# Optimization experiments

Measured on AMD Instinct MI355X. Metric: run time of the kernel, lower is better.

## Reference

```python
import math
import jax
import jax.numpy as jnp
from jax import lax

D_MODEL = 1024
BATCH = 16
SEQ = 256
DEPTH = 4
DEC_BATCH = 8
DEC_SEQ = 2048
PAST_LEN = 512

GRID_W = 64
N_MIXERS = 3
N_LAYERS_A = (DEPTH + 2) // N_MIXERS
N_LAYERS_B = (DEPTH + 1) // N_MIXERS
N_LAYERS_C = DEPTH // N_MIXERS
D_FF = 4 * D_MODEL
N_MOD = 6
EPS = 1e-6
ROPE_THETA = 10000.0
Q_BLOCK = 128
H_A = 8
DK_A = 128
DV_A = 128
WK_A = H_A * DK_A
WV_A = H_A * DV_A
CONV_K = 3
CHUNK = 64
H_B = 8
Q_LORA = 384
KV_LORA = 256
NOPE_B = 128
ROPE_B = 64
V_B = 128
H_C = 8
KVH_C = 2
HD_C = 128


def rms_norm(x, g):
    xf = x.astype(jnp.float32)
    y = xf * lax.rsqrt(jnp.mean(xf * xf, axis=-1, keepdims=True) + EPS)
    return (y * g.astype(jnp.float32)).astype(x.dtype)


def l2_norm(x):
    xf = x.astype(jnp.float32)
    return (xf * lax.rsqrt(jnp.sum(xf * xf, axis=-1, keepdims=True) + EPS)).astype(x.dtype)


def adaln(cond, w_mod, b_mod):
    m = jax.nn.silu(cond) @ w_mod + b_mod
    return jnp.split(m[:, None, :], N_MOD, axis=-1)


def modulated_norm(x, g, shift, scale):
    return rms_norm(x, g) * (1 + scale) + shift


def sq_relu_mlp(h, w_in, w_out):
    return jnp.square(jax.nn.relu(h @ w_in)) @ w_out


def grid_positions(rows):
    row = jnp.repeat(jnp.arange(rows, dtype=jnp.float32), GRID_W)
    col = jnp.tile(jnp.arange(GRID_W, dtype=jnp.float32), rows)
    return row, col


def rope_1d(x, pos):
    half = x.shape[-1] // 2
    freqs = ROPE_THETA ** (-jnp.arange(half, dtype=jnp.float32) / half)
    ang = pos[:, None] * freqs[None, :]
    cos = jnp.cos(ang)[None, :, None, :]
    sin = jnp.sin(ang)[None, :, None, :]
    x1 = x[..., :half].astype(jnp.float32)
    x2 = x[..., half:].astype(jnp.float32)
    return jnp.concatenate([x1 * cos - x2 * sin, x1 * sin + x2 * cos], axis=-1).astype(x.dtype)


def axial_rope(x, row_pos, col_pos):
    half = x.shape[-1] // 2
    return jnp.concatenate([rope_1d(x[..., :half], row_pos), rope_1d(x[..., half:], col_pos)], axis=-1)


def block_attention(q, k, v):
    b, sq, h, dk = q.shape
    hk, dv = k.shape[2], v.shape[-1]
    grp = h // hk
    scale = dk ** -0.5
    qb = jnp.moveaxis(q.reshape(b, sq // Q_BLOCK, Q_BLOCK, hk, grp, dk), 1, 0)

    def one_block(q_blk):
        s = jnp.einsum('bqkgd,bskd->bkgqs', q_blk, k, preferred_element_type=jnp.float32) * scale
        p = jax.nn.softmax(s, axis=-1).astype(v.dtype)
        return jnp.einsum('bkgqs,bskd->bqkgd', p, v)

    o = lax.map(one_block, qb)
    return jnp.moveaxis(o, 0, 1).reshape(b, sq, h, dv)


def centred_depthwise_conv(x, w):
    pad = (CONV_K - 1) // 2
    return lax.conv_general_dilated(x, w[:, None, :].astype(x.dtype), window_strides=(1,),
                                    padding=[(pad, pad)], dimension_numbers=('NWC', 'WIO', 'NWC'),
                                    feature_group_count=x.shape[-1])


def gated_delta_chunked(q, k, v, g, beta, s0):
    f32 = jnp.float32
    b, n_tok, h, _ = q.shape
    dv = v.shape[-1]
    n = n_tok // CHUNK

    def chunks(t):
        t = t.astype(f32).reshape((b, n, CHUNK, h) + t.shape[3:])
        return jnp.moveaxis(t, 3, 1)

    qc, kc, vc, gc, bc = map(chunks, (q, k, v, g, beta))
    gcum = jnp.cumsum(gc, axis=-1)
    idx = jnp.arange(CHUNK)
    incl = idx[:, None] >= idx[None, :]
    strict = idx[:, None] > idx[None, :]
    decay = jnp.exp(jnp.where(incl, gcum[..., :, None] - gcum[..., None, :], -jnp.inf))
    kb = kc * bc[..., None]
    a_mat = jnp.where(strict, jnp.einsum('bhncd,bhnmd->bhncm', kb, kc) * decay, 0.0)
    lower = a_mat + jnp.eye(CHUNK, dtype=f32)
    rhs = jnp.concatenate([vc * bc[..., None], kb * jnp.exp(gcum)[..., None]], axis=-1)
    sol = lax.linalg.triangular_solve(lower, rhs, left_side=True, lower=True, unit_diagonal=True)
    u, w = sol[..., :dv], sol[..., dv:]
    qk = jnp.einsum('bhncd,bhnmd->bhncm', qc, kc) * decay
    q_dec = qc * jnp.exp(gcum)[..., None]
    k_dec = kc * jnp.exp(gcum[..., -1:] - gcum)[..., None]
    g_tot = jnp.exp(gcum[..., -1])
    xs = tuple(jnp.moveaxis(t, 2, 0) for t in (u, w, qk, q_dec, k_dec, g_tot))

    def step(state, xs_i):
        u_i, w_i, qk_i, qd_i, kd_i, gt_i = xs_i
        v_new = u_i - jnp.einsum('bhcd,bhde->bhce', w_i, state)
        o_i = jnp.einsum('bhcd,bhde->bhce', qd_i, state) + jnp.einsum('bhcm,bhme->bhce', qk_i, v_new)
        state = state * gt_i[..., None, None] + jnp.einsum('bhcd,bhce->bhde', kd_i, v_new)
        return state, o_i

    s_fin, o = lax.scan(step, s0.astype(f32), xs)
    o = jnp.transpose(o, (1, 0, 3, 2, 4)).reshape(b, n_tok, h, dv)
    return o.astype(v.dtype), s_fin


def gdn_mixer(h, p, s0_fwd, s0_bwd):
    w_in, conv_w, a_log, dt_bias, out_norm, w_out = p
    b, s, _ = h.shape
    proj = h @ w_in
    n_qkv = 2 * WK_A + WV_A
    qkv = jax.nn.silu(centred_depthwise_conv(proj[..., :n_qkv], conv_w))
    z = proj[..., n_qkv:n_qkv + WV_A]
    gb = proj[..., n_qkv + WV_A:].astype(jnp.float32).reshape(b, s, 2, 2, H_A)
    q = l2_norm(qkv[..., :WK_A].reshape(b, s, H_A, DK_A)) * (DK_A ** -0.5)
    k = l2_norm(qkv[..., WK_A:2 * WK_A].reshape(b, s, H_A, DK_A))
    v = qkv[..., 2 * WK_A:].reshape(b, s, H_A, DV_A)
    g = -jnp.exp(a_log.astype(jnp.float32)) * jax.nn.softplus(gb[:, :, 0] + dt_bias.astype(jnp.float32))
    beta = jax.nn.sigmoid(gb[:, :, 1])
    o_f, s_f = gated_delta_chunked(q, k, v, g[:, :, 0], beta[:, :, 0], s0_fwd)
    rev = lambda t: jnp.flip(t, axis=1)
    o_b, s_b = gated_delta_chunked(rev(q), rev(k), rev(v), rev(g[:, :, 1]), rev(beta[:, :, 1]), s0_bwd)
    o = rms_norm(o_f + rev(o_b), out_norm) * jax.nn.silu(z).reshape(b, s, H_A, DV_A)
    return o.reshape(b, s, WV_A) @ w_out, s_f, s_b


def mla_project(h, p):
    w_down, q_lat_g, kv_lat_g, w_uq, w_ukv, qn_nope, qn_rope, kn_nope, kn_rope, w_out = p
    b, s, _ = h.shape
    proj = h @ w_down
    cq = rms_norm(proj[..., :Q_LORA], q_lat_g)
    ckv = rms_norm(proj[..., Q_LORA:Q_LORA + KV_LORA], kv_lat_g)
    k_rope = rms_norm(proj[..., Q_LORA + KV_LORA:], kn_rope)
    q = (cq @ w_uq).reshape(b, s, H_B, NOPE_B + ROPE_B)
    return rms_norm(q[..., :NOPE_B], qn_nope), rms_norm(q[..., NOPE_B:], qn_rope), ckv, k_rope


def mla_keys_values(ckv, k_rope, p):
    w_ukv, kn_nope = p[4], p[7]
    b, s, _ = ckv.shape
    kv = (ckv @ w_ukv).reshape(b, s, H_B, NOPE_B + V_B)
    k_nope = rms_norm(kv[..., :NOPE_B], kn_nope)
    k_rope_h = jnp.broadcast_to(k_rope[:, :, None, :], (b, s, H_B, ROPE_B))
    return jnp.concatenate([k_nope, k_rope_h], axis=-1), kv[..., NOPE_B:]


def mla_context(h, p):
    b, s, _ = h.shape
    q_nope, q_rope, ckv, k_rope = mla_project(h, p)
    k, v = mla_keys_values(ckv, k_rope, p)
    o = block_attention(jnp.concatenate([q_nope, q_rope], axis=-1), k, v)
    return o.reshape(b, s, H_B * V_B) @ p[9], ckv, k_rope


def mla_latent(h, ckv_ctx, krope_ctx, row_pos, col_pos, p):
    b, s, _ = h.shape
    q_nope, q_rope, ckv, k_rope = mla_project(h, p)
    q_rope = axial_rope(q_rope, row_pos, col_pos)
    k_rope = axial_rope(k_rope[:, :, None, :], row_pos, col_pos)[:, :, 0]
    k_lat, v_lat = mla_keys_values(ckv, k_rope, p)
    k_ctx, v_ctx = mla_keys_values(ckv_ctx, krope_ctx, p)
    o = block_attention(jnp.concatenate([q_nope, q_rope], axis=-1),
                        jnp.concatenate([k_ctx, k_lat], axis=1), jnp.concatenate([v_ctx, v_lat], axis=1))
    return o.reshape(b, s, H_B * V_B) @ p[9]


def gqa_project(h, p):
    w_in, q_g, k_g, _ = p
    b, s, _ = h.shape
    proj = h @ w_in
    q = rms_norm(proj[..., :H_C * HD_C].reshape(b, s, H_C, HD_C), q_g)
    k = rms_norm(proj[..., H_C * HD_C:(H_C + KVH_C) * HD_C].reshape(b, s, KVH_C, HD_C), k_g)
    v = proj[..., (H_C + KVH_C) * HD_C:].reshape(b, s, KVH_C, HD_C)
    return q, k, v


def gqa_context(h, p):
    b, s, _ = h.shape
    q, k, v = gqa_project(h, p)
    o = block_attention(q, k, v)
    return o.reshape(b, s, H_C * HD_C) @ p[3], k, v


def gqa_latent(h, k_ctx, v_ctx, row_pos, col_pos, p):
    b, s, _ = h.shape
    q, k, v = gqa_project(h, p)
    q = axial_rope(q, row_pos, col_pos)
    k = axial_rope(k, row_pos, col_pos)
    o = block_attention(q, jnp.concatenate([k_ctx, k], axis=1), jnp.concatenate([v_ctx, v], axis=1))
    return o.reshape(b, s, H_C * HD_C) @ p[3]


def setup_inputs(seed: int = 0) -> dict:
    key = jax.random.key(seed)
    keys = iter(jax.random.split(key, 64))
    f32 = jnp.float32
    d = D_MODEL

    def normal(shape, scale):
        return scale * jax.random.normal(next(keys), shape, f32)

    def gain(shape):
        return 1.0 + 0.05 * jax.random.normal(next(keys), shape, f32)

    a_log = jnp.log(jax.random.uniform(next(keys), (N_LAYERS_A, 2, H_A), f32, 1.0, 16.0))
    dt = jnp.exp(jax.random.uniform(next(keys), (N_LAYERS_A, 2, H_A), f32, math.log(1e-3), math.log(1e-1)))
    dt_bias = dt + jnp.log(-jnp.expm1(-dt))
    return {
        'x_prompt': normal((BATCH, SEQ, d), 1.0),
        'x_sample': normal((DEC_BATCH, DEC_SEQ, d), 1.0),
        'state_gdn_fwd': normal((DEC_BATCH, N_LAYERS_A, H_A, DK_A, DV_A), 0.2),
        'state_gdn_bwd': normal((DEC_BATCH, N_LAYERS_A, H_A, DK_A, DV_A), 0.2),
        'cache_mla_ckv': normal((DEC_BATCH, N_LAYERS_B, PAST_LEN, KV_LORA), 1.0),
        'cache_mla_krope': normal((DEC_BATCH, N_LAYERS_B, PAST_LEN, ROPE_B), 1.0),
        'cache_gqa_k': normal((DEC_BATCH, N_LAYERS_C, PAST_LEN, KVH_C, HD_C), 1.0),
        'cache_gqa_v': normal((DEC_BATCH, N_LAYERS_C, PAST_LEN, KVH_C, HD_C), 1.0),
        'c': normal((DEC_BATCH, d), 1.0),
        'c_ctx': normal((d,), 1.0),
        'norm_mix': gain((DEPTH, d)),
        'norm_mlp': gain((DEPTH, d)),
# ... rest of the reference not shown
```

## Files before the change

kernel.hip:

```cpp
#include <hip/hip_runtime.h>
#include <hip/hip_cooperative_groups.h>
#include <cstdio>
namespace cg = cooperative_groups;

typedef unsigned short u16;
typedef __attribute__((ext_vector_type(8))) short bf16x8;
typedef __attribute__((ext_vector_type(4))) short bf16x4;
typedef __attribute__((ext_vector_type(4))) float f32x4;
typedef __attribute__((ext_vector_type(4))) unsigned u32x4;
typedef __attribute__((ext_vector_type(2))) unsigned u32x2;

#define DI __device__ __forceinline__

constexpr int NTOK = 20480;
constexpr int NPROMPT = 4096;
constexpr float EPS = 1e-6f;

constexpr size_t WS_MODS = 0;
constexpr size_t MODS_BYTES = 4ull * 9 * 6144 * 4;
constexpr size_t WS_BAR = 917504;
constexpr size_t WS_ROPE = 1048576;
constexpr size_t WS_WMIX = 1114112;
constexpr size_t WS_WMLP = 14090240;
constexpr size_t WS_HBUF = 30867456;
constexpr size_t WS_OBUF = 72810496;
constexpr size_t WS_R    = 114753536;
constexpr size_t R_ABUF = 0;
constexpr size_t R_PROJ = 0;
constexpr size_t R_VBUF = 167772160;
constexpr size_t R_TBUF = 209715200;
constexpr size_t R_GBUF = 251658240;
constexpr size_t R_GCB  = 254279680;
constexpr size_t R_BETA = 255590400;
constexpr size_t R_DPROJ = 0;
constexpr size_t R_Q    = 0;
constexpr size_t R_CQ   = 62914560;
constexpr size_t R_CKV  = 78643200;
constexpr size_t R_KM   = 91226112;
constexpr size_t R_VTM  = 166723584;
constexpr size_t R_KG   = 41943040;
constexpr size_t R_VTG  = 54525952;
constexpr size_t WM_IN = 0;
constexpr size_t WM_OUT = 4325376;
constexpr size_t WM_UQ = 5373952;
constexpr size_t WM_UKV = 5963776;
constexpr size_t O_SF = 20971520, O_SB = 25165824, O_CKV = 29360128, O_KR = 30408704, O_GK = 30670848, O_GV = 31719424;

struct P {
  const float* in[36];
  float* out;
  char* ws;
};

typedef __attribute__((ext_vector_type(2))) float f32x2_t;
typedef __attribute__((ext_vector_type(2))) __bf16 bf16x2_t;
DI u16 f2bf(float x) { return __builtin_bit_cast(u16, (__bf16)x); }
DI float bf2f(u16 h) { return __uint_as_float(((unsigned)h) << 16); }
DI unsigned pack2(float a, float b) { f32x2_t v; v[0] = a; v[1] = b; return __builtin_bit_cast(unsigned, __builtin_convertvector(v, bf16x2_t)); }
DI float bflo(unsigned w) { return __uint_as_float(w << 16); }
DI float bfhi(unsigned w) { return __uint_as_float(w & 0xffff0000u); }
DI f32x4 mma(bf16x8 a, bf16x8 b, f32x4 c) { return __builtin_amdgcn_mfma_f32_16x16x32_bf16(a, b, c, 0, 0, 0); }
DI bf16x8 pack8(f32x4 a, f32x4 b) {
  u32x4 p; p[0] = pack2(a[0], a[1]); p[1] = pack2(a[2], a[3]); p[2] = pack2(b[0], b[1]); p[3] = pack2(b[2], b[3]);
  return __builtin_bit_cast(bf16x8, p);
}
DI bf16x8 ld8(const u16* p) { return *(const bf16x8*)p; }
DI bf16x8 ld44(const u16* p0, const u16* p1) {
  u32x2 a = *(const u32x2*)p0; u32x2 b = *(const u32x2*)p1;
  u32x4 r; r[0] = a[0]; r[1] = a[1]; r[2] = b[0]; r[3] = b[1];
  return __builtin_bit_cast(bf16x8, r);
}
DI void st4bf(u16* p, float a, float b, float c, float d) { u32x2 v; v[0] = pack2(a, b); v[1] = pack2(c, d); *(u32x2*)p = v; }
DI float wave_sum(float v) {
  v += __shfl_xor(v, 1); v += __shfl_xor(v, 2); v += __shfl_xor(v, 4); v += __shfl_xor(v, 8); v += __shfl_xor(v, 16); v += __shfl_xor(v, 32);
  return v;
}
DI float sum_g(float v) { v += __shfl_xor(v, 16); v += __shfl_xor(v, 32); return v; }
DI int opaque_tid() { int t = threadIdx.x; asm volatile("" : "+v"(t)); return t; }
DI int opaque_bid() { int t = __builtin_amdgcn_readfirstlane((int)blockIdx.x); asm volatile("" : "+s"(t)); return t; }
DI char* opaque_ptr(char* q) {
  unsigned lo = __builtin_amdgcn_readfirstlane((unsigned)(size_t)q), hi = __builtin_amdgcn_readfirstlane((unsigned)((size_t)q >> 32));
  asm volatile("" : "+s"(lo), "+s"(hi));
  typedef __attribute__((address_space(1))) char gchar_t;
  return (char*)(gchar_t*)(((size_t)hi << 32) | (size_t)lo);
}
template <class T> DI T* as_global(T* q) { typedef __attribute__((address_space(1))) T gT; return (T*)(gT*)q; }
#define GIN(i) as_global(p.in[i])
#define GOUT as_global(p.out)
DI int cond_of(int t) { return t < NPROMPT ? 0 : 1 + ((t - NPROMPT) >> 11); }
DI int kvrow_of_tok(int t) { return t < NPROMPT ? t : NPROMPT + ((t - NPROMPT) >> 11) * 2560 + 512 + ((t - NPROMPT) & 2047); }

template <int NI, class Epi>
DI void gemm_tile(const u16* __restrict__ A, int lda, const u16* __restrict__ Bt, int ldb, int K, int m0, int n0, u16* smem, Epi& epi) {
  constexpr int MI = 16 / NI;
  constexpr int WN = 8 / NI;
  const int tid = opaque_tid(), lane = tid & 63, wid = tid >> 6, l15 = lane & 15, g = lane >> 4;
  const int wm = wid / WN, wn = wid % WN;
  u16* sA = smem; u16* sB = smem + 128 * 64;
  f32x4 acc[MI][NI];
#pragma unroll
  for (int mi = 0; mi < MI; ++mi)
#pragma unroll
    for (int ni = 0; ni < NI; ++ni) { acc[mi][ni][0] = 0.f; acc[mi][ni][1] = 0.f; acc[mi][ni][2] = 0.f; acc[mi][ni][3] = 0.f; }
  const int lrow = tid >> 3, lkc = (tid & 7) * 8;
  const int wofs = lrow * 64 + (((tid & 7) ^ ((lrow >> 1) & 7)) * 8);
  const int rsw = (l15 >> 1) & 7;
  const int rofs0 = l15 * 64 + ((g ^ rsw) * 8), rofs1 = l15 * 64 + (((4 + g) ^ rsw) * 8);
  const u16* pa = A + (size_t)(m0 + lrow) * lda + lkc;
  const u16* pb = Bt + (size_t)(n0 + lrow) * ldb + lkc;
  u32x4 ra[2][4], rb[2][4];
  const int nk = K >> 6;
#pragma unroll
  for (int i = 0; i < 4; ++i) { ra[0][i] = *(const u32x4*)(pa + (size_t)i * 32 * lda); rb[0][i] = *(const u32x4*)(pb + (size_t)i * 32 * ldb); }
#pragma unroll
  for (int i = 0; i < 4; ++i) { ra[1][i] = *(const u32x4*)(pa + (size_t)i * 32 * lda + 64); rb[1][i] = *(const u32x4*)(pb + (size_t)i * 32 * ldb + 64); }
  for (int kt = 0; kt < nk; kt += 2) {
// ... 350 lines not shown
#pragma unroll
      for (int qi = 0; qi < 2; ++qi)
#pragma unroll
        for (int kj = 0; kj < 4; ++kj) { st[qi][kj][0] = 0.f; st[qi][kj][1] = 0.f; st[qi][kj][2] = 0.f; st[qi][kj][3] = 0.f; }
#pragma unroll
      for (int ks = 0; ks < KS; ++ks) {
#pragma unroll
        for (int kj = 0; kj < 4; ++kj) {
          const int kc = ks * 4 + g;
          const int kpos = (CPR == 16) ? (kc ^ l15) : ((kc & ~7) | ((kc & 7) ^ ((l15 >> 1) & 7)));
          const bf16x8 ka = ld8(sK + (kj * 16 + l15) * KSTR + kpos * 8);
          __builtin_amdgcn_s_setprio(1);
          st[0][kj] = mma(ka, qf[0][ks], st[0][kj]);
          st[1][kj] = mma(ka, qf[1][ks], st[1][kj]);
          __builtin_amdgcn_s_setprio(0);
        }
        __builtin_amdgcn_sched_barrier(0);
      }
      bf16x8 pf[2][2];
#pragma unroll
      for (int qi = 0; qi < 2; ++qi) {
        float mx = -1e30f;
#pragma unroll
        for (int kj = 0; kj < 4; ++kj)
#pragma unroll
          for (int r = 0; r < 4; ++r) mx = fmaxf(mx, st[qi][kj][r]);
        mx = fmaxf(mx, __shfl_xor(mx, 16)); mx = fmaxf(mx, __shfl_xor(mx, 32));
        const float mnew = fmaxf(mrun[qi], mx);
        const float alpha = __builtin_amdgcn_exp2f((mrun[qi] - mnew) * sc);
        mrun[qi] = mnew;
        float ps = 0.f;
        const float mneg = -mnew * sc;
#pragma unroll
        for (int kj = 0; kj < 4; ++kj)
#pragma unroll
          for (int r = 0; r < 4; ++r) { const float pv = __builtin_amdgcn_exp2f(fmaf(st[qi][kj][r], sc, mneg)); st[qi][kj][r] = pv; ps += pv; }
        lrun[qi] = lrun[qi] * alpha + ps;
#pragma unroll
        for (int dj = 0; dj < 8; ++dj) { ot[qi][dj][0] *= alpha; ot[qi][dj][1] *= alpha; ot[qi][dj][2] *= alpha; ot[qi][dj][3] *= alpha; }
        pf[qi][0] = pack8(st[qi][0], st[qi][1]);
        pf[qi][1] = pack8(st[qi][2], st[qi][3]);
        __builtin_amdgcn_sched_barrier(0);
      }
      if (more) {
#pragma unroll
        for (int i = 0; i < 4; ++i) rv[i] = *(const u32x4*)(Vtp + (size_t)i * 32 * kvlen + toffV);
      }
      __builtin_amdgcn_sched_barrier(0);
#pragma unroll
      for (int kk = 0; kk < 2; ++kk)
#pragma unroll
        for (int dj = 0; dj < 8; ++dj) {
          const bf16x8 va = ld8(sV + (dj * 16 + l15) * 64 + (((kk * 4 + g) ^ ((l15 >> 1) & 7)) * 8));
          __builtin_amdgcn_s_setprio(1);
          ot[0][dj] = mma(va, pf[0][kk], ot[0][dj]);
          ot[1][dj] = mma(va, pf[1][kk], ot[1][dj]);
          __builtin_amdgcn_s_setprio(0);
          if ((dj & 3) == 3) __builtin_amdgcn_sched_barrier(0);
        }
    }
#pragma unroll
    for (int qi = 0; qi < 2; ++qi) {
      const float inv = 1.f / sum_g(lrun[qi]);
      u16* dst = obuf + (size_t)(qrow0 + qi * 16 + l15) * 1024 + h * 128 + g * 4;
#pragma unroll
      for (int dj = 0; dj < 8; ++dj) st4bf(dst + dj * 16, ot[qi][dj][0] * inv, ot[qi][dj][1] * inv, ot[qi][dj][2] * inv, ot[qi][dj][3] * inv);
    }
  }
}

DI void gdn_chunk_phase(const P& p, int j, char* smem_raw) {
  const int bid = opaque_bid();
  char* const ws = opaque_ptr(as_global(p.ws));
  u16* sK = (u16*)smem_raw;
  float* sA = (float*)(smem_raw + 17408);
  float* sG = (float*)(smem_raw + 17408 + 32768);
  float* sBt = sG + 128;
  const int tid = opaque_tid(), lane = tid & 63, wid = tid >> 6, l15 = lane & 15, g = lane >> 4;
  const u16* proj = (const u16*)(ws + WS_R + R_PROJ);
  u16* qn = (u16*)(ws + WS_HBUF); u16* kn = (u16*)(ws + WS_OBUF); u16* vb = (u16*)(ws + WS_R + R_VBUF);
  u16* Tbuf = (u16*)(ws + WS_R + R_TBUF);
  const float* gbuf = (const float*)(ws + WS_R + R_GBUF);
  float* gcb = (float*)(ws + WS_R + R_GCB); float* betab = (float*)(ws + WS_R + R_BETA);
  const float* conv = GIN(17) + (size_t)j * 3 * 3072;
  const float* a_log = GIN(18) + j * 16; const float* dt_bias = GIN(19) + j * 16;
  for (int unit = bid; unit < 2560; unit += gridDim.x) {
    const int cgi = unit >> 3, h = unit & 7;
    int c, nch; if (cgi < 64) { c = cgi & 3; nch = 4; } else { c = (cgi - 64) & 31; nch = 32; }
    const int t0 = cgi * 64;
    const bool has_prev = c > 0, has_next = c < nch - 1;
    __syncthreads();
    {
      const int r = tid >> 4, cc = (tid & 15) * 8;
#pragma unroll
      for (int part = 0; part < 3; ++part) {
        const int ch = part * 1024 + h * 128 + cc;
        float w0[8], w1[8], w2[8];
#pragma unroll
        for (int e = 0; e < 8; ++e) { w0[e] = conv[ch + e]; w1[e] = conv[3072 + ch + e]; w2[e] = conv[6144 + ch + e]; }
        u16* dstb = part == 0 ? qn : (part == 1 ? kn : vb);
        for (int it = 0; it < 4; ++it) {
          const int i = it * 16 + r, t = t0 + i;
          const u16* src = proj + (size_t)t * 4096 + ch;
          const u32x4 xc = *(const u32x4*)src;
          u32x4 xp = {0u, 0u, 0u, 0u}, xn = {0u, 0u, 0u, 0u};
          if (i > 0 || has_prev) xp = *(const u32x4*)(src - 4096);
          if (i < 63 || has_next) xn = *(const u32x4*)(src + 4096);
          float y[8];
#pragma unroll
          for (int e = 0; e < 4; ++e) {
            float a = w0[2 * e] * bflo(xp[e]) + w1[2 * e] * bflo(xc[e]) + w2[2 * e] * bflo(xn[e]);
            float b = w0[2 * e + 1] * bfhi(xp[e]) + w1[2 * e + 1] * bfhi(xc[e]) + w2[2 * e + 1] * bfhi(xn[e]);
            y[2 * e] = a / (1.f + __expf(-a)); y[2 * e + 1] = b / (1.f + __expf(-b));
          }
          if (part < 2) {
            float ss = 0.f;
#pragma unroll
            for (int e = 0; e < 8; ++e) ss += y[e] * y[e];
            ss += __shfl_xor(ss, 1); ss += __shfl_xor(ss, 2); ss += __shfl_xor(ss, 4); ss += __shfl_xor(ss, 8);
            const float rs = rsqrtf(ss + EPS) * (part == 0 ? 0.08838834764831845f : 1.f);
#pragma unroll
            for (int e = 0; e < 8; ++e) y[e] *= rs;
          }
          u32x4 o; o[0] = pack2(y[0], y[1]); o[1] = pack2(y[2], y[3]); o[2] = pack2(y[4], y[5]); o[3] = pack2(y[6], y[7]);
          *(u32x4*)(dstb + (size_t)t * 1024 + h * 128 + cc) = o;
          if (part == 1) *(u32x4*)(sK + i * 136 + cc) = o;
        }
      }
    }
    if (tid < 128) {
      const int dir = tid >> 6, L = tid & 63;
      const int i = dir ? 63 - L : L;
      const float* gb = gbuf + (size_t)(t0 + i) * 32;
      const float gin = gb[dir * 8 + h], bin = gb[16 + dir * 8 + h];
      const float x = gin + dt_bias[dir * 8 + h];
      const float sp = fmaxf(x, 0.f) + log1pf(expf(-fabsf(x)));
      float gv = -expf(a_log[dir * 8 + h]) * sp;
      const float bt = 1.f / (1.f + expf(-bin));
#pragma unroll
      for (int off = 1; off < 64; off <<= 1) { const float v = __shfl_up(gv, off); if (L >= off) gv += v; }
      sG[dir * 64 + i] = gv; sBt[dir * 64 + i] = bt;
      gcb[((size_t)(t0 + i) * 8 + h) * 2 + dir] = gv; betab[((size_t)(t0 + i) * 8 + h) * 2 + dir] = bt;
    }
    __syncthreads();
    {
      f32x4 ga[4];
#pragma unroll
      for (int mt = 0; mt < 4; ++mt) { ga[mt][0] = 0.f; ga[mt][1] = 0.f; ga[mt][2] = 0.f; ga[mt][3] = 0.f; }
#pragma unroll
      for (int ks = 0; ks < 4; ++ks) {
        const bf16x8 a = ld8(sK + (wid * 16 + l15) * 136 + ks * 32 + g * 8);
#pragma unroll
        for (int mt = 0; mt < 4; ++mt) { const bf16x8 b = ld8(sK + (mt * 16 + l15) * 136 + ks * 32 + g * 8); ga[mt] = mma(a, b, ga[mt]); }
      }
#pragma unroll
      for (int dir = 0; dir < 2; ++dir)
#pragma unroll
        for (int mt = 0; mt < 4; ++mt)
#pragma unroll
          for (int r = 0; r < 4; ++r) {
            const int i = wid * 16 + g * 4 + r, m = mt * 16 + l15;
            const bool valid = dir ? (i < m) : (i > m);
            const float val = valid ? sBt[dir * 64 + i] * ga[mt][r] * __expf(sG[dir * 64 + i] - sG[dir * 64 + m]) : 0.f;
            const int ii = dir ? 63 - i : i, mm = dir ? 63 - m : m;
            sA[dir * 4096 + ii * 64 + mm] = val;
          }
    }
    __syncthreads();
    if (wid < 2) {
      const int dir = wid;
      float* Am = sA + dir * 4096;
      for (int i = 0; i < 64; ++i) {
        float a = (i == lane) ? 1.f : 0.f;
        int m = 0;
        for (; m + 8 <= i; m += 8) {
          const float4 a0 = *(const float4*)(Am + i * 64 + m), a1 = *(const float4*)(Am + i * 64 + m + 4);
          float tv[8];
#pragma unroll
          for (int e = 0; e < 8; ++e) tv[e] = Am[(m + e) * 64 + lane];
          a -= a0.x * tv[0]; a -= a0.y * tv[1]; a -= a0.z * tv[2]; a -= a0.w * tv[3];
          a -= a1.x * tv[4]; a -= a1.y * tv[5]; a -= a1.z * tv[6]; a -= a1.w * tv[7];
        }
        for (; m < i; ++m) a -= Am[i * 64 + m] * Am[m * 64 + lane];
        Am[i * 64 + lane] = a;
      }
      const int mn = dir ? 63 - lane : lane;
      const float bm = sBt[dir * 64 + mn];
      u16* Td = Tbuf + ((size_t)unit * 2 + dir) * 4096;
#pragma unroll 4
      for (int i = 0; i < 64; ++i) { const int in_ = dir ? 63 - i : i; Td[in_ * 64 + mn] = f2bf(Am[i * 64 + lane] * bm); }
    }
  }
}

DI void gdn_scan_phase(const P& p, int j, char* smem_raw) {
  const int bid = opaque_bid();
  char* const ws = opaque_ptr(as_global(p.ws));
  u16* sK = (u16*)smem_raw;
  u16* sKT = sK + 64 * 136;
  u16* sVT = sKT + 128 * 72;
  u16* sST = sVT + 32 * 72;
  u16* sVN = sST + 32 * 136;
  u16* sVD = sVN + 32 * 72;
  float* sGc = (float*)(sVD + 32 * 72);
  const int tid = opaque_tid(), lane = tid & 63, w = tid >> 6, l15 = lane & 15, g = lane >> 4;
  const u16* qn = (const u16*)(ws + WS_HBUF); const u16* kn = (const u16*)(ws + WS_OBUF); const u16* vb = (const u16*)(ws + WS_R + R_VBUF);
  const u16* Tbuf = (const u16*)(ws + WS_R + R_TBUF);
  const float* gcb = (const float*)(ws + WS_R + R_GCB);
  u16* obase = (u16*)(ws + WS_R + R_PROJ);
  for (int wk = bid; wk < 1536; wk += gridDim.x) {
    int seq, rem;
    if (wk < 512) { seq = 16 + (wk >> 6); rem = wk & 63; } else { seq = (wk - 512) >> 6; rem = (wk - 512) & 63; }
    const int h = rem >> 3, dir = (rem >> 2) & 1, dvq = rem & 3;
    const int nch = seq < 16 ? 4 : 32;
    const int cgb = seq < 16 ? seq * 4 : 64 + (seq - 16) * 32;
    f32x4 S[2][2];
    if (seq >= 16) {
      const float* s0 = GIN(2 + dir) + (((size_t)(seq - 16) * 2 + j) * 8 + h) * 16384;
#pragma unroll
      for (int dt = 0; dt < 2; ++dt)
#pragma unroll
        for (int et = 0; et < 2; ++et)
#pragma unroll
          for (int r = 0; r < 4; ++r) S[dt][et][r] = s0[(size_t)(w * 32 + dt * 16 + g * 4 + r) * 128 + dvq * 32 + et * 16 + l15];
    } else {
#pragma unroll
      for (int dt = 0; dt < 2; ++dt)
#pragma unroll
        for (int et = 0; et < 2; ++et) { S[dt][et][0] = 0.f; S[dt][et][1] = 0.f; S[dt][et][2] = 0.f; S[dt][et][3] = 0.f; }
    }
    __syncthreads();
#pragma unroll
    for (int dt = 0; dt < 2; ++dt)
#pragma unroll
      for (int et = 0; et < 2; ++et) st4bf(sST + (et * 16 + l15) * 136 + w * 32 + dt * 16 + g * 4, S[dt][et][0], S[dt][et][1], S[dt][et][2], S[dt][et][3]);
    u32x4 pk[4], pv; bf16x8 pq[4], pt[2]; float pg = 0.f;
#define SCAN_PREFETCH(cc) do { \
      const int t0n_ = (cgb + (cc)) * 64; const int unitn_ = (cgb + (cc)) * 8 + h; \
      _Pragma("unroll") for (int i = 0; i < 4; ++i) { const int row = tid & 63, dc = ((tid >> 6) + 4 * i) * 8; pk[i] = *(const u32x4*)(kn + (size_t)(t0n_ + row) * 1024 + h * 128 + dc); } \
      { const int row = tid & 63, ec = (tid >> 6) * 8; pv = *(const u32x4*)(vb + (size_t)(t0n_ + row) * 1024 + h * 128 + dvq * 32 + ec); } \
      if (tid < 64) pg = gcb[((size_t)(t0n_ + tid) * 8 + h) * 2 + dir]; \
      _Pragma("unroll") for (int ks = 0; ks < 4; ++ks) pq[ks] = ld8(qn + (size_t)(t0n_ + w * 16 + l15) * 1024 + h * 128 + ks * 32 + g * 8); \
      _Pragma("unroll") for (int ks = 0; ks < 2; ++ks) pt[ks] = ld8(Tbuf + ((size_t)unitn_ * 2 + dir) * 4096 + (w * 16 + l15) * 64 + ks * 32 + g * 8); \
    } while (0)
    SCAN_PREFETCH(dir ? nch - 1 : 0);
    for (int step = 0; step < nch; ++step) {
      const int c = dir ? nch - 1 - step : step;
      const int t0 = (cgb + c) * 64;
      const int unit = (cgb + c) * 8 + h;
#pragma unroll
      for (int i = 0; i < 4; ++i) {
        const int row = tid & 63, dc = ((tid >> 6) + 4 * i) * 8;
        const u32x4 v = pk[i];
        *(u32x4*)(sK + row * 136 + dc) = v;
#pragma unroll
        for (int e = 0; e < 4; ++e) { sKT[(dc + 2 * e) * 72 + row] = (u16)(v[e] & 0xffffu); sKT[(dc + 2 * e + 1) * 72 + row] = (u16)(v[e] >> 16); }
      }
      {
        const int row = tid & 63, ec = (tid >> 6) * 8;
        const u32x4 v = pv;
#pragma unroll
        for (int e = 0; e < 4; ++e) { sVT[(ec + 2 * e) * 72 + row] = (u16)(v[e] & 0xffffu); sVT[(ec + 2 * e + 1) * 72 + row] = (u16)(v[e] >> 16); }
      }
      if (tid < 64) sGc[tid] = pg;
      bf16x8 qf[4], tf[2];
#pragma unroll
      for (int ks = 0; ks < 4; ++ks) qf[ks] = pq[ks];
#pragma unroll
      for (int ks = 0; ks < 2; ++ks) tf[ks] = pt[ks];
      __syncthreads();
      if (step + 1 < nch) { const int cn = dir ? nch - 2 - step : step + 1; SCAN_PREFETCH(cn); }
      const float gl = dir ? sGc[0] : sGc[63];
      f32x4 ua[2];
#pragma unroll
      for (int et = 0; et < 2; ++et) {
        ua[et][0] = 0.f; ua[et][1] = 0.f; ua[et][2] = 0.f; ua[et][3] = 0.f;
#pragma unroll
        for (int ks = 0; ks < 2; ++ks) ua[et] = mma(tf[ks], ld8(sVT + (et * 16 + l15) * 72 + ks * 32 + g * 8), ua[et]);
      }
      bf16x8 tf2[2];
#pragma unroll
      for (int ks = 0; ks < 2; ++ks) {
        const u32x4 tw = __builtin_bit_cast(u32x4, tf[ks]);
        u32x4 o;
#pragma unroll
        for (int e = 0; e < 4; ++e) {
          const int m = ks * 32 + g * 8 + 2 * e;
          o[e] = pack2(bflo(tw[e]) * __expf(sGc[m]), bfhi(tw[e]) * __expf(sGc[m + 1]));
        }
        tf2[ks] = __builtin_bit_cast(bf16x8, o);
      }
      bf16x8 wf[4];
#pragma unroll
      for (int kq = 0; kq < 4; ++kq) {
        f32x4 wa[2];
#pragma unroll
        for (int hh = 0; hh < 2; ++hh) {
          const int dt = kq * 2 + hh;
          wa[hh][0] = 0.f; wa[hh][1] = 0.f; wa[hh][2] = 0.f; wa[hh][3] = 0.f;
#pragma unroll
          for (int ks = 0; ks < 2; ++ks) wa[hh] = mma(ld8(sKT + (dt * 16 + l15) * 72 + ks * 32 + g * 8), tf2[ks], wa[hh]);
        }
        wf[kq] = pack8(wa[0], wa[1]);
      }
      f32x4 vn[2];
#pragma unroll
      for (int et = 0; et < 2; ++et) {
        f32x4 a; a[0] = 0.f; a[1] = 0.f; a[2] = 0.f; a[3] = 0.f;
#pragma unroll
        for (int kq = 0; kq < 4; ++kq) { const u16* sp = sST + (et * 16 + l15) * 136 + kq * 32 + g * 4; a = mma(wf[kq], ld44(sp, sp + 16), a); }
        vn[et][0] = ua[et][0] - a[0]; vn[et][1] = ua[et][1] - a[1]; vn[et][2] = ua[et][2] - a[2]; vn[et][3] = ua[et][3] - a[3];
      }
      bf16x8 qkf[2];
      {
        const int iq = w * 16 + l15;
        const float gi = sGc[iq];
#pragma unroll
        for (int kk = 0; kk < 2; ++kk) {
          f32x4 ka[2];
#pragma unroll
          for (int hh = 0; hh < 2; ++hh) {
            const int mt = kk * 2 + hh;
            ka[hh][0] = 0.f; ka[hh][1] = 0.f; ka[hh][2] = 0.f; ka[hh][3] = 0.f;
#pragma unroll
            for (int ks = 0; ks < 4; ++ks) ka[hh] = mma(ld8(sK + (mt * 16 + l15) * 136 + ks * 32 + g * 8), qf[ks], ka[hh]);
#pragma unroll
            for (int r = 0; r < 4; ++r) {
              const int m = mt * 16 + g * 4 + r;
              const bool valid = dir ? (iq <= m) : (iq >= m);
              ka[hh][r] = valid ? ka[hh][r] * __expf(gi - sGc[m]) : 0.f;
            }
          }
          qkf[kk] = pack8(ka[0], ka[1]);
        }
      }
#pragma unroll
      for (int et = 0; et < 2; ++et) {
        const int i0 = w * 16 + g * 4;
        st4bf(sVN + (et * 16 + l15) * 72 + i0, vn[et][0], vn[et][1], vn[et][2], vn[et][3]);
        st4bf(sVD + (et * 16 + l15) * 72 + i0, vn[et][0] * __expf(gl - sGc[i0]), vn[et][1] * __expf(gl - sGc[i0 + 1]), vn[et][2] * __expf(gl - sGc[i0 + 2]), vn[et][3] * __expf(gl - sGc[i0 + 3]));
      }
      __syncthreads();
#pragma unroll
      for (int et = 0; et < 2; ++et) {
        f32x4 a1; a1[0] = 0.f; a1[1] = 0.f; a1[2] = 0.f; a1[3] = 0.f;
#pragma unroll
        for (int ks = 0; ks < 4; ++ks) a1 = mma(qf[ks], ld8(sST + (et * 16 + l15) * 136 + ks * 32 + g * 8), a1);
        f32x4 a2; a2[0] = 0.f; a2[1] = 0.f; a2[2] = 0.f; a2[3] = 0.f;
#pragma unroll
        for (int kk = 0; kk < 2; ++kk) { const u16* sp = sVN + (et * 16 + l15) * 72 + kk * 32 + g * 4; a2 = mma(qkf[kk], ld44(sp, sp + 16), a2); }
#pragma unroll
        for (int r = 0; r < 4; ++r) {
          const int i = w * 16 + g * 4 + r;
          const float o = a1[r] * __expf(sGc[i]) + a2[r];
          obase[(size_t)(t0 + i) * 4096 + dir * 1024 + h * 128 + dvq * 32 + et * 16 + l15] = f2bf(o);
        }
      }
      {
        const float eg = __expf(gl);
#pragma unroll
        for (int dt = 0; dt < 2; ++dt)
#pragma unroll
          for (int et = 0; et < 2; ++et) {
            f32x4 a; a[0] = S[dt][et][0] * eg; a[1] = S[dt][et][1] * eg; a[2] = S[dt][et][2] * eg; a[3] = S[dt][et][3] * eg;
#pragma unroll
            for (int kk = 0; kk < 2; ++kk) a = mma(ld8(sKT + (w * 32 + dt * 16 + l15) * 72 + kk * 32 + g * 8), ld8(sVD + (et * 16 + l15) * 72 + kk * 32 + g * 8), a);
            S[dt][et] = a;
          }
      }
      __syncthreads();
#pragma unroll
      for (int dt = 0; dt < 2; ++dt)
#pragma unroll
        for (int et = 0; et < 2; ++et) st4bf(sST + (et * 16 + l15) * 136 + w * 32 + dt * 16 + g * 4, S[dt][et][0], S[dt][et][1], S[dt][et][2], S[dt][et][3]);
    }
    if (seq < 16) {
      float* so = GOUT + (dir ? O_SB : O_SF) + (((size_t)seq * 2 + j) * 8 + h) * 16384;
#pragma unroll
      for (int dt = 0; dt < 2; ++dt)
#pragma unroll
        for (int et = 0; et < 2; ++et)
#pragma unroll
          for (int r = 0; r < 4; ++r) so[(size_t)(w * 32 + dt * 16 + g * 4 + r) * 128 + dvq * 32 + et * 16 + l15] = S[dt][et][r];
    }
  }
}

#define XB_TMO      128
#define XB_XCNT(j)  (256  + 64 * (j))
#define XB_XSUB(j)  (1280 + 64 * (j))
#define XB_XGEN(j)  (2304 + 64 * (j))
#define XB_TOP      3328
#define XB_TOPGEN   3392
#define XCD_BAR_WORDS 3456
#define XB_SPIN_CAP (1u << 20)
#define LAS __attribute__((address_space(3)))
DI unsigned xb_ld(unsigned* p)              { return __hip_atomic_load(p, __ATOMIC_RELAXED, __HIP_MEMORY_SCOPE_AGENT); }
DI unsigned xb_add(unsigned* p, unsigned v) { return __hip_atomic_fetch_add(p, v, __ATOMIC_RELAXED, __HIP_MEMORY_SCOPE_AGENT); }
DI unsigned xb_xcc_id() { return (unsigned)__builtin_amdgcn_s_getreg((3 << 11) | 20) & 0xFu; }
#define XB_SPIN(cond, bar) do { unsigned _sp = 0; while (cond) { __builtin_amdgcn_s_sleep(1); \
    if ((++_sp & 255u) == 0u) { if (xb_ld(&(bar)[XB_TMO])) break; if (_sp > XB_SPIN_CAP) { atomicAdd(&(bar)[XB_TMO], 1u); break; } } } } while (0)
struct XcdBarrier { unsigned* bar; unsigned x; volatile LAS unsigned* st; };
DI XcdBarrier xcd_barrier_post(unsigned* bar, volatile LAS unsigned* st) {
  XcdBarrier b; b.bar = bar; b.x = xb_xcc_id(); b.st = st;
  if (threadIdx.x == 0) (void)xb_add(&bar[XB_XCNT(b.x)], 1u);
  return b;
}
DI void xcd_barrier_complete(unsigned* bar, unsigned x, unsigned& nloc, unsigned& nx) {
  const unsigned Gn = gridDim.x * gridDim.y * gridDim.z;
  unsigned sum, cnt, mine, sp = 0u;
  for (;;) {
    sum = 0u; cnt = 0u; mine = 0u;
#pragma unroll
    for (unsigned j = 0; j < 16; ++j) { const unsigned c = xb_ld(&bar[XB_XCNT(j)]); sum += c; cnt += (c > 0u) ? 1u : 0u; mine = (j == x) ? c : mine; }
    if (sum == Gn) break;
    __builtin_amdgcn_s_sleep(1);
    if ((++sp & 255u) == 0u) { if (xb_ld(&bar[XB_TMO])) break; if (sp > XB_SPIN_CAP) { atomicAdd(&bar[XB_TMO], 1u); break; } }
  }
  nloc = mine > 0u ? mine : 1u; nx = cnt > 0u ? cnt : 1u;
}
DI void xcd_barrier(const XcdBarrier& b) {
  asm volatile("s_waitcnt vmcnt(0)" ::: "memory");
  __syncthreads();
  if (threadIdx.x == 0) {
    unsigned* bar = b.bar;
    __builtin_amdgcn_s_waitcnt(0);
    unsigned nloc = b.st[0], nx = b.st[1];
    if (nloc == 0u) { xcd_barrier_complete(bar, b.x, nloc, nx); b.st[0] = nloc; b.st[1] = nx; }
    const unsigned old = xb_add(&bar[XB_XSUB(b.x)], 1u);
    const unsigned gen = old / nloc;
    if (old + 1u == (gen + 1u) * nloc) {
      __builtin_amdgcn_fence(__ATOMIC_RELEASE, "agent");
      asm volatile("s_waitcnt vmcnt(0)" ::: "memory");
      const unsigned og = xb_add(&bar[XB_TOP], 1u);
      const unsigned tg = og / nx;
      if (og + 1u == (tg + 1u) * nx) xb_add(&bar[XB_TOPGEN], 1u);
      else XB_SPIN(xb_ld(&bar[XB_TOPGEN]) == tg, bar);
      __builtin_amdgcn_fence(__ATOMIC_ACQUIRE, "agent");
      xb_add(&bar[XB_XGEN(b.x)], 1u);
      asm volatile("s_waitcnt vmcnt(0)" ::: "memory");
    } else {
      XB_SPIN(xb_ld(&bar[XB_XGEN(b.x)]) == gen, bar);
      __builtin_amdgcn_fence(__ATOMIC_ACQUIRE, "agent");
      asm volatile("s_waitcnt vmcnt(0)" ::: "memory");
    }
  }
  __syncthreads();
}

// ... 284 lines not shown
```

Before: 5.704 ms.

## Precompute gate exponentials, batch LDS loads ahead of MFMAs in GDN scan

The chunk phase now also writes exp(g) and exp(gtotal - g) per token, head and direction, so the scan phase reads them instead of evaluating many __expf calls per step. The scan inner loop is reorganised so each MFMA group first loads its LDS operands into registers, fenced by sched_barrier, to overlap LDS latency with matrix work. The q prefetch is replaced by a direct load, and the work-item index mapping is permuted so adjacent blocks take different heads. The cost is two extra workspace buffers and higher register pressure from the staged fragments.

```diff
diff --git a/kernel.hip b/kernel.hip
--- a/kernel.hip
+++ b/kernel.hip
@@ -32,6 +32,8 @@
 constexpr size_t R_GBUF = 251658240;
 constexpr size_t R_GCB  = 254279680;
 constexpr size_t R_BETA = 255590400;
+constexpr size_t R_EG   = 256901120;
+constexpr size_t R_ED   = 258211840;
 constexpr size_t R_DPROJ = 0;
 constexpr size_t R_Q    = 0;
 constexpr size_t R_CQ   = 62914560;
@@ -548,6 +550,7 @@
   u16* Tbuf = (u16*)(ws + WS_R + R_TBUF);
   const float* gbuf = (const float*)(ws + WS_R + R_GBUF);
   float* gcb = (float*)(ws + WS_R + R_GCB); float* betab = (float*)(ws + WS_R + R_BETA);
+  float* egb = (float*)(ws + WS_R + R_EG); float* edb = (float*)(ws + WS_R + R_ED);
   const float* conv = GIN(17) + (size_t)j * 3 * 3072;
   const float* a_log = GIN(18) + j * 16; const float* dt_bias = GIN(19) + j * 16;
   for (int unit = bid; unit < 2560; unit += gridDim.x) {
@@ -607,6 +610,7 @@
       for (int off = 1; off < 64; off <<= 1) { const float v = __shfl_up(gv, off); if (L >= off) gv += v; }
       sG[dir * 64 + i] = gv; sBt[dir * 64 + i] = bt;
       gcb[((size_t)(t0 + i) * 8 + h) * 2 + dir] = gv; betab[((size_t)(t0 + i) * 8 + h) * 2 + dir] = bt;
+      { const float gtot = __shfl(gv, 63); egb[((size_t)(t0 + i) * 8 + h) * 2 + dir] = expf(gv); edb[((size_t)(t0 + i) * 8 + h) * 2 + dir] = expf(gtot - gv); }
     }
     __syncthreads();
     {
@@ -669,15 +673,18 @@
   u16* sVN = sST + 32 * 136;
   u16* sVD = sVN + 32 * 72;
   float* sGc = (float*)(sVD + 32 * 72);
+  float* sE = sGc + 64;
+  float* sD = sE + 64;
   const int tid = opaque_tid(), lane = tid & 63, w = tid >> 6, l15 = lane & 15, g = lane >> 4;
   const u16* qn = (const u16*)(ws + WS_HBUF); const u16* kn = (const u16*)(ws + WS_OBUF); const u16* vb = (const u16*)(ws + WS_R + R_VBUF);
   const u16* Tbuf = (const u16*)(ws + WS_R + R_TBUF);
   const float* gcb = (const float*)(ws + WS_R + R_GCB);
+  const float* egb = (const float*)(ws + WS_R + R_EG); const float* edb = (const float*)(ws + WS_R + R_ED);
   u16* obase = (u16*)(ws + WS_R + R_PROJ);
   for (int wk = bid; wk < 1536; wk += gridDim.x) {
     int seq, rem;
     if (wk < 512) { seq = 16 + (wk >> 6); rem = wk & 63; } else { seq = (wk - 512) >> 6; rem = (wk - 512) & 63; }
-    const int h = rem >> 3, dir = (rem >> 2) & 1, dvq = rem & 3;
+    const int h = rem & 7, dir = (rem >> 5) & 1, dvq = (rem >> 3) & 3;
     const int nch = seq < 16 ? 4 : 32;
     const int cgb = seq < 16 ? seq * 4 : 64 + (seq - 16) * 32;
     f32x4 S[2][2];
@@ -700,13 +707,12 @@
     for (int dt = 0; dt < 2; ++dt)
 #pragma unroll
       for (int et = 0; et < 2; ++et) st4bf(sST + (et * 16 + l15) * 136 + w * 32 + dt * 16 + g * 4, S[dt][et][0], S[dt][et][1], S[dt][et][2], S[dt][et][3]);
-    u32x4 pk[4], pv; bf16x8 pq[4], pt[2]; float pg = 0.f;
+    u32x4 pk[4], pv; bf16x8 pt[2]; float pg = 0.f, pe = 0.f, pd = 0.f;
 #define SCAN_PREFETCH(cc) do { \
       const int t0n_ = (cgb + (cc)) * 64; const int unitn_ = (cgb + (cc)) * 8 + h; \
       _Pragma("unroll") for (int i = 0; i < 4; ++i) { const int row = tid & 63, dc = ((tid >> 6) + 4 * i) * 8; pk[i] = *(const u32x4*)(kn + (size_t)(t0n_ + row) * 1024 + h * 128 + dc); } \
       { const int row = tid & 63, ec = (tid >> 6) * 8; pv = *(const u32x4*)(vb + (size_t)(t0n_ + row) * 1024 + h * 128 + dvq * 32 + ec); } \
-      if (tid < 64) pg = gcb[((size_t)(t0n_ + tid) * 8 + h) * 2 + dir]; \
-      _Pragma("unroll") for (int ks = 0; ks < 4; ++ks) pq[ks] = ld8(qn + (size_t)(t0n_ + w * 16 + l15) * 1024 + h * 128 + ks * 32 + g * 8); \
+      if (tid < 64) { const size_t gi_ = ((size_t)(t0n_ + tid) * 8 + h) * 2 + dir; pg = gcb[gi_]; pe = egb[gi_]; pd = edb[gi_]; } \
       _Pragma("unroll") for (int ks = 0; ks < 2; ++ks) pt[ks] = ld8(Tbuf + ((size_t)unitn_ * 2 + dir) * 4096 + (w * 16 + l15) * 64 + ks * 32 + g * 8); \
     } while (0)
     SCAN_PREFETCH(dir ? nch - 1 : 0);
@@ -728,101 +734,170 @@
 #pragma unroll
         for (int e = 0; e < 4; ++e) { sVT[(ec + 2 * e) * 72 + row] = (u16)(v[e] & 0xffffu); sVT[(ec + 2 * e + 1) * 72 + row] = (u16)(v[e] >> 16); }
       }
-      if (tid < 64) sGc[tid] = pg;
+      if (tid < 64) { sGc[tid] = pg; sE[tid] = pe; sD[tid] = pd; }
       bf16x8 qf[4], tf[2];
 #pragma unroll
-      for (int ks = 0; ks < 4; ++ks) qf[ks] = pq[ks];
+      for (int ks = 0; ks < 4; ++ks) qf[ks] = ld8(qn + (size_t)(t0 + w * 16 + l15) * 1024 + h * 128 + ks * 32 + g * 8);
 #pragma unroll
       for (int ks = 0; ks < 2; ++ks) tf[ks] = pt[ks];
       __syncthreads();
       if (step + 1 < nch) { const int cn = dir ? nch - 2 - step : step + 1; SCAN_PREFETCH(cn); }
       const float gl = dir ? sGc[0] : sGc[63];
+      bf16x8 wf[4];
       f32x4 ua[2];
-#pragma unroll
-      for (int et = 0; et < 2; ++et) {
-        ua[et][0] = 0.f; ua[et][1] = 0.f; ua[et][2] = 0.f; ua[et][3] = 0.f;
-#pragma unroll
-        for (int ks = 0; ks < 2; ++ks) ua[et] = mma(tf[ks], ld8(sVT + (et * 16 + l15) * 72 + ks * 32 + g * 8), ua[et]);
-      }
-      bf16x8 tf2[2];
-#pragma unroll
-      for (int ks = 0; ks < 2; ++ks) {
-        const u32x4 tw = __builtin_bit_cast(u32x4, tf[ks]);
-        u32x4 o;
-#pragma unroll
-        for (int e = 0; e < 4; ++e) {
-          const int m = ks * 32 + g * 8 + 2 * e;
-          o[e] = pack2(bflo(tw[e]) * __expf(sGc[m]), bfhi(tw[e]) * __expf(sGc[m + 1]));
-        }
-        tf2[ks] = __builtin_bit_cast(bf16x8, o);
-      }
-      bf16x8 wf[4];
-#pragma unroll
-      for (int kq = 0; kq < 4; ++kq) {
-        f32x4 wa[2];
+      {
+        bf16x8 vtf[2][2], ktf[4][2];
+        f32x4 egm[2][2];
+#pragma unroll
+        for (int et = 0; et < 2; ++et)
+#pragma unroll
+          for (int ks = 0; ks < 2; ++ks) vtf[et][ks] = ld8(sVT + (et * 16 + l15) * 72 + ks * 32 + g * 8);
+#pragma unroll
+        for (int ks = 0; ks < 2; ++ks) { egm[ks][0] = *(const f32x4*)(sE + ks * 32 + g * 8); egm[ks][1] = *(const f32x4*)(sE + ks * 32 + g * 8 + 4); }
+#pragma unroll
+        for (int dt = 0; dt < 4; ++dt)
+#pragma unroll
+          for (int ks = 0; ks < 2; ++ks) ktf[dt][ks] = ld8(sKT + (dt * 16 + l15) * 72 + ks * 32 + g * 8);
+        __builtin_amdgcn_sched_barrier(0);
+#pragma unroll
+        for (int et = 0; et < 2; ++et) {
+          ua[et][0] = 0.f; ua[et][1] = 0.f; ua[et][2] = 0.f; ua[et][3] = 0.f;
+#pragma unroll
+          for (int ks = 0; ks < 2; ++ks) ua[et] = mma(tf[ks], vtf[et][ks], ua[et]);
+        }
+#pragma unroll
+        for (int ks = 0; ks < 2; ++ks) {
+          const u32x4 tw = __builtin_bit_cast(u32x4, tf[ks]);
+          u32x4 o;
+#pragma unroll
+          for (int e = 0; e < 4; ++e) o[e] = pack2(bflo(tw[e]) * egm[ks][e >> 1][(2 * e) & 3], bfhi(tw[e]) * egm[ks][e >> 1][(2 * e + 1) & 3]);
+          tf[ks] = __builtin_bit_cast(bf16x8, o);
+        }
+#pragma unroll
+        for (int kq = 0; kq < 2; ++kq) {
+          f32x4 wa[2];
+#pragma unroll
+          for (int hh = 0; hh < 2; ++hh) {
+            wa[hh][0] = 0.f; wa[hh][1] = 0.f; wa[hh][2] = 0.f; wa[hh][3] = 0.f;
+#pragma unroll
+            for (int ks = 0; ks < 2; ++ks) wa[hh] = mma(ktf[kq * 2 + hh][ks], tf[ks], wa[hh]);
+          }
+          wf[kq] = pack8(wa[0], wa[1]);
+        }
+        __builtin_amdgcn_sched_barrier(0);
+      }
+      {
+        bf16x8 ktf[4][2];
+#pragma unroll
+        for (int dt = 0; dt < 4; ++dt)
+#pragma unroll
+          for (int ks = 0; ks < 2; ++ks) ktf[dt][ks] = ld8(sKT + ((4 + dt) * 16 + l15) * 72 + ks * 32 + g * 8);
+        __builtin_amdgcn_sched_barrier(0);
+#pragma unroll
+        for (int kq = 2; kq < 4; ++kq) {
+          f32x4 wa[2];
+#pragma unroll
+          for (int hh = 0; hh < 2; ++hh) {
+            wa[hh][0] = 0.f; wa[hh][1] = 0.f; wa[hh][2] = 0.f; wa[hh][3] = 0.f;
+#pragma unroll
+            for (int ks = 0; ks < 2; ++ks) wa[hh] = mma(ktf[(kq - 2) * 2 + hh][ks], tf[ks], wa[hh]);
+          }
+          wf[kq] = pack8(wa[0], wa[1]);
+        }
+        __builtin_amdgcn_sched_barrier(0);
+      }
+      const int iq = w * 16 + l15;
+      const float gi = sGc[iq];
+      const f32x4 dvec = *(const f32x4*)(sD + w * 16 + g * 4);
+      f32x4 vn[2];
+      bf16x8 qkf[2];
+#pragma unroll
+      for (int kk = 0; kk < 2; ++kk) {
+        bf16x8 kf[2][4];
+        f32x4 gcm[2];
+#pragma unroll
+        for (int hh = 0; hh < 2; ++hh)
+#pragma unroll
+          for (int ks = 0; ks < 4; ++ks) kf[hh][ks] = ld8(sK + ((kk * 2 + hh) * 16 + l15) * 136 + ks * 32 + g * 8);
+#pragma unroll
+        for (int hh = 0; hh < 2; ++hh) gcm[hh] = *(const f32x4*)(sGc + (kk * 2 + hh) * 16 + g * 4);
+        bf16x8 stp[2][4];
+        if (kk == 0) {
+#pragma unroll
+          for (int et = 0; et < 2; ++et)
+#pragma unroll
+            for (int kq = 0; kq < 4; ++kq) { const u16* sp = sST + (et * 16 + l15) * 136 + kq * 32 + g * 4; stp[et][kq] = ld44(sp, sp + 16); }
+        }
+        __builtin_amdgcn_sched_barrier(0);
+        if (kk == 0) {
+#pragma unroll
+          for (int et = 0; et < 2; ++et) {
+            f32x4 a; a[0] = 0.f; a[1] = 0.f; a[2] = 0.f; a[3] = 0.f;
+#pragma unroll
+            for (int kq = 0; kq < 4; ++kq) a = mma(wf[kq], stp[et][kq], a);
+            vn[et][0] = ua[et][0] - a[0]; vn[et][1] = ua[et][1] - a[1]; vn[et][2] = ua[et][2] - a[2]; vn[et][3] = ua[et][3] - a[3];
+          }
+        }
+        f32x4 ka[2];
 #pragma unroll
         for (int hh = 0; hh < 2; ++hh) {
-          const int dt = kq * 2 + hh;
-          wa[hh][0] = 0.f; wa[hh][1] = 0.f; wa[hh][2] = 0.f; wa[hh][3] = 0.f;
-#pragma unroll
-          for (int ks = 0; ks < 2; ++ks) wa[hh] = mma(ld8(sKT + (dt * 16 + l15) * 72 + ks * 32 + g * 8), tf2[ks], wa[hh]);
-        }
-        wf[kq] = pack8(wa[0], wa[1]);
-      }
-      f32x4 vn[2];
-#pragma unroll
-      for (int et = 0; et < 2; ++et) {
-        f32x4 a; a[0] = 0.f; a[1] = 0.f; a[2] = 0.f; a[3] = 0.f;
-#pragma unroll
-        for (int kq = 0; kq < 4; ++kq) { const u16* sp = sST + (et * 16 + l15) * 136 + kq * 32 + g * 4; a = mma(wf[kq], ld44(sp, sp + 16), a); }
-        vn[et][0] = ua[et][0] - a[0]; vn[et][1] = ua[et][1] - a[1]; vn[et][2] = ua[et][2] - a[2]; vn[et][3] = ua[et][3] - a[3];
-      }
-      bf16x8 qkf[2];
-      {
-        const int iq = w * 16 + l15;
-        const float gi = sGc[iq];
-#pragma unroll
-        for (int kk = 0; kk < 2; ++kk) {
-          f32x4 ka[2];
-#pragma unroll
-          for (int hh = 0; hh < 2; ++hh) {
-            const int mt = kk * 2 + hh;
-            ka[hh][0] = 0.f; ka[hh][1] = 0.f; ka[hh][2] = 0.f; ka[hh][3] = 0.f;
-#pragma unroll
-            for (int ks = 0; ks < 4; ++ks) ka[hh] = mma(ld8(sK + (mt * 16 + l15) * 136 + ks * 32 + g * 8), qf[ks], ka[hh]);
-#pragma unroll
-            for (int r = 0; r < 4; ++r) {
-              const int m = mt * 16 + g * 4 + r;
-              const bool valid = dir ? (iq <= m) : (iq >= m);
-              ka[hh][r] = valid ? ka[hh][r] * __expf(gi - sGc[m]) : 0.f;
-            }
+          const int mt = kk * 2 + hh;
+          ka[hh][0] = 0.f; ka[hh][1] = 0.f; ka[hh][2] = 0.f; ka[hh][3] = 0.f;
+#pragma unroll
+          for (int ks = 0; ks < 4; ++ks) ka[hh] = mma(kf[hh][ks], qf[ks], ka[hh]);
+#pragma unroll
+          for (int r = 0; r < 4; ++r) {
+            const int m = mt * 16 + g * 4 + r;
+            const bool valid = dir ? (iq <= m) : (iq >= m);
+            ka[hh][r] = ka[hh][r] * __expf(valid ? gi - gcm[hh][r] : -1e30f);
           }
-          qkf[kk] = pack8(ka[0], ka[1]);
-        }
+        }
+        qkf[kk] = pack8(ka[0], ka[1]);
+        __builtin_amdgcn_sched_barrier(0);
       }
 #pragma unroll
       for (int et = 0; et < 2; ++et) {
         const int i0 = w * 16 + g * 4;
         st4bf(sVN + (et * 16 + l15) * 72 + i0, vn[et][0], vn[et][1], vn[et][2], vn[et][3]);
-        st4bf(sVD + (et * 16 + l15) * 72 + i0, vn[et][0] * __expf(gl - sGc[i0]), vn[et][1] * __expf(gl - sGc[i0 + 1]), vn[et][2] * __expf(gl - sGc[i0 + 2]), vn[et][3] * __expf(gl - sGc[i0 + 3]));
+        st4bf(sVD + (et * 16 + l15) * 72 + i0, vn[et][0] * dvec[0], vn[et][1] * dvec[1], vn[et][2] * dvec[2], vn[et][3] * dvec[3]);
       }
       __syncthreads();
-#pragma unroll
-      for (int et = 0; et < 2; ++et) {
-        f32x4 a1; a1[0] = 0.f; a1[1] = 0.f; a1[2] = 0.f; a1[3] = 0.f;
-#pragma unroll
-        for (int ks = 0; ks < 4; ++ks) a1 = mma(qf[ks], ld8(sST + (et * 16 + l15) * 136 + ks * 32 + g * 8), a1);
-        f32x4 a2; a2[0] = 0.f; a2[1] = 0.f; a2[2] = 0.f; a2[3] = 0.f;
-#pragma unroll
-        for (int kk = 0; kk < 2; ++kk) { const u16* sp = sVN + (et * 16 + l15) * 72 + kk * 32 + g * 4; a2 = mma(qkf[kk], ld44(sp, sp + 16), a2); }
-#pragma unroll
-        for (int r = 0; r < 4; ++r) {
-          const int i = w * 16 + g * 4 + r;
-          const float o = a1[r] * __expf(sGc[i]) + a2[r];
-          obase[(size_t)(t0 + i) * 4096 + dir * 1024 + h * 128 + dvq * 32 + et * 16 + l15] = f2bf(o);
-        }
-      }
       {
+        bf16x8 stn[2][4], vnp[2][2];
+#pragma unroll
+        for (int et = 0; et < 2; ++et)
+#pragma unroll
+          for (int ks = 0; ks < 4; ++ks) stn[et][ks] = ld8(sST + (et * 16 + l15) * 136 + ks * 32 + g * 8);
+#pragma unroll
+        for (int et = 0; et < 2; ++et)
+#pragma unroll
+          for (int kk = 0; kk < 2; ++kk) { const u16* sp = sVN + (et * 16 + l15) * 72 + kk * 32 + g * 4; vnp[et][kk] = ld44(sp, sp + 16); }
+        const f32x4 egi = *(const f32x4*)(sE + w * 16 + g * 4);
+        __builtin_amdgcn_sched_barrier(0);
+#pragma unroll
+        for (int et = 0; et < 2; ++et) {
+          f32x4 a1; a1[0] = 0.f; a1[1] = 0.f; a1[2] = 0.f; a1[3] = 0.f;
+#pragma unroll
+          for (int ks = 0; ks < 4; ++ks) a1 = mma(qf[ks], stn[et][ks], a1);
+          f32x4 a2; a2[0] = 0.f; a2[1] = 0.f; a2[2] = 0.f; a2[3] = 0.f;
+#pragma unroll
+          for (int kk = 0; kk < 2; ++kk) a2 = mma(qkf[kk], vnp[et][kk], a2);
+#pragma unroll
+          for (int r = 0; r < 4; ++r) {
+            const int i = w * 16 + g * 4 + r;
+            const float o = a1[r] * egi[r] + a2[r];
+            obase[(size_t)(t0 + i) * 4096 + dir * 1024 + h * 128 + dvq * 32 + et * 16 + l15] = f2bf(o);
+          }
+        }
+        __builtin_amdgcn_sched_barrier(0);
+      }
+      {
+        bf16x8 ktf2[2][2], vdf[2][2];
+#pragma unroll
+        for (int dt = 0; dt < 2; ++dt)
+#pragma unroll
+          for (int kk = 0; kk < 2; ++kk) { ktf2[dt][kk] = ld8(sKT + (w * 32 + dt * 16 + l15) * 72 + kk * 32 + g * 8); vdf[dt][kk] = ld8(sVD + (dt * 16 + l15) * 72 + kk * 32 + g * 8); }
+        __builtin_amdgcn_sched_barrier(0);
         const float eg = __expf(gl);
 #pragma unroll
         for (int dt = 0; dt < 2; ++dt)
@@ -830,7 +905,7 @@
           for (int et = 0; et < 2; ++et) {
             f32x4 a; a[0] = S[dt][et][0] * eg; a[1] = S[dt][et][1] * eg; a[2] = S[dt][et][2] * eg; a[3] = S[dt][et][3] * eg;
 #pragma unroll
-            for (int kk = 0; kk < 2; ++kk) a = mma(ld8(sKT + (w * 32 + dt * 16 + l15) * 72 + kk * 32 + g * 8), ld8(sVD + (et * 16 + l15) * 72 + kk * 32 + g * 8), a);
+            for (int kk = 0; kk < 2; ++kk) a = mma(ktf2[dt][kk], vdf[et][kk], a);
             S[dt][et] = a;
           }
       }
```

Result: no change. 5.642 ms (-1.1%).
